# Performance work log

Measured on AMD Instinct MI355X. Metric: run time of the kernel, lower is better.

The kernel has to match this reference:

```python
import math
import jax
import jax.numpy as jnp
from jax import lax

D_MODEL = 1024
BATCH = 16
SEQ = 256
DEPTH = 1
DEC_BATCH = 8
DEC_SEQ = 4096
PAST_LEN = 512

GRID_W = 64
N_HEADS = 16
N_KV_HEADS = 4
HEAD_DIM = D_MODEL // N_HEADS
GQA_GROUP = N_HEADS // N_KV_HEADS
WINDOW = 128
BLOCK = 128
ROPE_BASE = 10000.0
D_HYENA = D_MODEL
HYENA_ORDER = 2
N_BANDS = 16
FILTER_EMB = 1 + 2 * N_BANDS
FILTER_WIDTH = 64
DECAY_MIN = math.log(100.0) / 1.5
DECAY_MAX = math.log(100.0) / 0.3
D_FF = 2816
N_MOD = 9
EPS = 1e-6
NEG_INF = -1e30

Q_COLS = N_HEADS * HEAD_DIM
KV_COLS = N_KV_HEADS * HEAD_DIM
HY_COLS = 3 * D_HYENA
GATE_COLS = 2 * D_MODEL
IN_COLS = Q_COLS + 2 * KV_COLS + HY_COLS + GATE_COLS
SPLIT_AT = (Q_COLS, Q_COLS + KV_COLS, Q_COLS + 2 * KV_COLS, Q_COLS + 2 * KV_COLS + HY_COLS)


def _rmsnorm(x, g):
    x32 = x.astype(jnp.float32)
    y = x32 * lax.rsqrt(jnp.mean(x32 * x32, axis=-1, keepdims=True) + EPS)
    return (y * g.astype(jnp.float32)).astype(x.dtype)


def _modulate(h, shift, scale):
    return h * (1.0 + scale) + shift


def _swiglu(h, w_gate_up, w_down):
    gate, up = jnp.split(h @ w_gate_up, 2, axis=-1)
    return (jax.nn.silu(gate) * up) @ w_down


def _axial_rope(x):
    n = x.shape[1]
    rows = n // GRID_W
    row = jnp.repeat(jnp.arange(rows), GRID_W)
    col = jnp.tile(jnp.arange(GRID_W), rows)
    n_freq = HEAD_DIM // 4
    inv = ROPE_BASE ** (-jnp.arange(n_freq, dtype=jnp.float32) / n_freq)

    def rot(xh, pos):
        ang = pos.astype(jnp.float32)[:, None] * inv[None, :]
        cos = jnp.cos(ang)[None, :, None, :]
        sin = jnp.sin(ang)[None, :, None, :]
        x1, x2 = jnp.split(xh.astype(jnp.float32), 2, axis=-1)
        return jnp.concatenate([x1 * cos - x2 * sin, x2 * cos + x1 * sin], axis=-1)

    xr, xc = jnp.split(x, 2, axis=-1)
    return jnp.concatenate([rot(xr, row), rot(xc, col)], axis=-1).astype(x.dtype)


def _attend(q, k, v, mask, sink):
    s = jnp.einsum('bqhgd,bkhd->bhgqk', q, k).astype(jnp.float32) * (1.0 / math.sqrt(HEAD_DIM))
    if mask is not None:
        s = jnp.where(mask, s, NEG_INF)
    sink_col = jnp.broadcast_to(sink.astype(jnp.float32).reshape(1, N_KV_HEADS, GQA_GROUP, 1, 1), s.shape[:-1] + (1,))
    p = jax.nn.softmax(jnp.concatenate([sink_col, s], axis=-1), axis=-1)[..., 1:]
    return jnp.einsum('bhgqk,bkhd->bqhgd', p.astype(v.dtype), v)


def _context_attention(q, k, v, sink):
    b, s_len = q.shape[:2]
    nb = s_len // BLOCK
    qb = q.reshape(b, nb, BLOCK, N_KV_HEADS, GQA_GROUP, HEAD_DIM)

    def block(i):
        qi = lax.dynamic_index_in_dim(qb, i, axis=1, keepdims=False)
        return _attend(qi, k, v, None, sink)

    o = lax.map(block, jnp.arange(nb))
    return jnp.moveaxis(o, 0, 1).reshape(b, s_len, Q_COLS)


def _latent_attention(q, k, v, ck, cv, sink):
    b, n = q.shape[:2]
    nb = n // BLOCK
    p_len = ck.shape[1]
    qb = q.reshape(b, nb, BLOCK, N_KV_HEADS, GQA_GROUP, HEAD_DIM)
    pad = ((0, 0), (BLOCK, BLOCK), (0, 0), (0, 0))
    kp = jnp.pad(k, pad)
    vp = jnp.pad(v, pad)
    ctx_mask = jnp.ones((BLOCK, p_len), dtype=bool)

    def block(i):
        qi = lax.dynamic_index_in_dim(qb, i, axis=1, keepdims=False)
        kw = lax.dynamic_slice_in_dim(kp, i * BLOCK, 3 * BLOCK, axis=1)
        vw = lax.dynamic_slice_in_dim(vp, i * BLOCK, 3 * BLOCK, axis=1)
        qpos = i * BLOCK + jnp.arange(BLOCK)
        kpos = (i - 1) * BLOCK + jnp.arange(3 * BLOCK)
        band = (jnp.abs(qpos[:, None] - kpos[None, :]) <= WINDOW) & (kpos[None, :] >= 0) & (kpos[None, :] < n)
        mask = jnp.concatenate([ctx_mask, band], axis=1)
        keys = jnp.concatenate([ck, kw], axis=1)
        vals = jnp.concatenate([cv, vw], axis=1)
        return _attend(qi, keys, vals, mask, sink)

    o = lax.map(block, jnp.arange(nb))
    return jnp.moveaxis(o, 0, 1).reshape(b, n, Q_COLS)


def _short_conv(u, w, bias):
    up = jnp.pad(u, ((0, 0), (1, 1), (0, 0)))
    return up[:, :-2] * w[0] + up[:, 1:-1] * w[1] + up[:, 2:] * w[2] + bias


def _hyena_filters_rfft(n, p):
    t = jnp.arange(n, dtype=jnp.float32) / max(n - 1, 1)
    bands = jnp.arange(1, N_BANDS + 1, dtype=jnp.float32)
    ang = 2.0 * math.pi * t[:, None] * bands[None, :]
    z = jnp.concatenate([t[:, None], jnp.cos(ang), jnp.sin(ang)], axis=-1)
    freq = p['filt_freq'].astype(jnp.float32)
    h = jnp.sin(freq * (z @ p['filt_w1'].astype(jnp.float32) + p['filt_b1'].astype(jnp.float32)))
    h = jnp.sin(freq * (h @ p['filt_w2'].astype(jnp.float32) + p['filt_b2'].astype(jnp.float32)))
    h = (h @ p['filt_w3'].astype(jnp.float32) + p['filt_b3'].astype(jnp.float32)).reshape(n, HYENA_ORDER, 2, D_HYENA)
    h = h * jnp.exp(-t[:, None, None, None] * jnp.abs(p['filt_decay'].astype(jnp.float32))[None])
    h = h / (jnp.sum(jnp.abs(h), axis=(0, 2), keepdims=True) + EPS)
    fwd = h[:, :, 0]
    bwd = h[:, :, 1]
    circ = jnp.concatenate([fwd, jnp.zeros_like(fwd[:1]), bwd[1:][::-1]], axis=0)
    return jnp.fft.rfft(circ, axis=0)


def _fftconv(z, kf, skip):
    n = z.shape[1]
    zf = jnp.fft.rfft(z, n=2 * n, axis=1)
    y = jnp.fft.irfft(zf * kf[None], n=2 * n, axis=1)[:, :n]
    return y + z * skip


def _hyena(u, p):
    n = u.shape[1]
    u32 = _short_conv(u, p['conv_w'], p['conv_b']).astype(jnp.float32)
    x1, x2, v = jnp.split(u32, 3, axis=-1)
    kf = _hyena_filters_rfft(n, p)
    skip = p['hyena_skip'].astype(jnp.float32)
    z = x1 * _fftconv(v, kf[:, 0], skip[0])
    z = x2 * _fftconv(z, kf[:, 1], skip[1])
    return z.astype(u.dtype)


def _layer(x, mod, p, ctx_kv):
    sh1, sc1, g1, sh2, sc2, g2, sh3, sc3, g3 = jnp.split(mod, N_MOD, axis=-1)
    h = _modulate(_rmsnorm(x, p['norm_ffn1']), sh1, sc1)
    x = x + 0.5 * g1 * _swiglu(h, p['ffn1_wi'], p['ffn1_wo'])

    h = _modulate(_rmsnorm(x, p['norm_mix']), sh2, sc2)
    b, n = h.shape[:2]
    q, k, v, hy_in, gates = jnp.split(h @ p['w_in'], SPLIT_AT, axis=-1)
    q = _rmsnorm(q.reshape(b, n, N_HEADS, HEAD_DIM), p['q_norm'])
    k = _rmsnorm(k.reshape(b, n, N_KV_HEADS, HEAD_DIM), p['k_norm'])
    v = v.reshape(b, n, N_KV_HEADS, HEAD_DIM)
    if ctx_kv is None:
        attn = _context_attention(q, k, v, p['attn_sink'])
        state = (k, v)
    else:
        attn = _latent_attention(_axial_rope(q), _axial_rope(k), v, ctx_kv[0], ctx_kv[1], p['attn_sink'])
        state = None
    hy = _hyena(hy_in, p)
    gate_a, gate_h = jnp.split(gates, 2, axis=-1)
    merged = jax.nn.sigmoid(gate_a) * (attn @ p['w_attn_branch']) + jax.nn.sigmoid(gate_h) * (hy @ p['w_hyena_branch'])
    x = x + g2 * (merged @ p['w_out'])

    h = _modulate(_rmsnorm(x, p['norm_ffn2']), sh3, sc3)
    x = x + 0.5 * g3 * _swiglu(h, p['ffn2_wi'], p['ffn2_wo'])
    return x, state


def _nrm(k, shape, scale=1.0):
    return scale * jax.random.normal(k, shape, jnp.float32)


def setup_inputs(seed: int = 0) -> dict:
    key = jax.random.key(seed)
    k = jax.random.split(key, 33)
    decay0 = jnp.broadcast_to(jnp.linspace(DECAY_MIN, DECAY_MAX, D_HYENA, dtype=jnp.float32), (DEPTH, HYENA_ORDER, 2, D_HYENA))
    return {
        'x_prompt': _nrm(k[0], (BATCH, SEQ, D_MODEL)),
        'x_sample': _nrm(k[1], (DEC_BATCH, DEC_SEQ, D_MODEL)),
        'cache_k': _nrm(k[2], (DEC_BATCH, DEPTH, PAST_LEN, N_KV_HEADS, HEAD_DIM)),
        'cache_v': _nrm(k[3], (DEC_BATCH, DEPTH, PAST_LEN, N_KV_HEADS, HEAD_DIM)),
        'c': _nrm(k[4], (DEC_BATCH, D_MODEL)),
        'c_ctx': _nrm(k[5], (D_MODEL,)),
        'w_mod': _nrm(k[6], (DEPTH, D_MODEL, N_MOD * D_MODEL), D_MODEL ** -0.5),
        'b_mod': _nrm(k[7], (DEPTH, N_MOD * D_MODEL), 0.02),
        'norm_ffn1': 1.0 + _nrm(k[8], (DEPTH, D_MODEL), 0.02),
        'ffn1_wi': _nrm(k[9], (DEPTH, D_MODEL, 2 * D_FF), D_MODEL ** -0.5),
        'ffn1_wo': _nrm(k[10], (DEPTH, D_FF, D_MODEL), D_FF ** -0.5),
        'norm_mix': 1.0 + _nrm(k[11], (DEPTH, D_MODEL), 0.02),
        'w_in': _nrm(k[12], (DEPTH, D_MODEL, IN_COLS), D_MODEL ** -0.5),
        'q_norm': 1.0 + _nrm(k[13], (DEPTH, HEAD_DIM), 0.02),
        'k_norm': 1.0 + _nrm(k[14], (DEPTH, HEAD_DIM), 0.02),
        'attn_sink': _nrm(k[15], (DEPTH, N_HEADS), 0.5),
        'conv_w': _nrm(k[16], (DEPTH, 3, HY_COLS), 3.0 ** -0.5),
        'conv_b': _nrm(k[17], (DEPTH, HY_COLS), 0.01),
        'filt_w1': _nrm(k[18], (DEPTH, FILTER_EMB, FILTER_WIDTH), FILTER_EMB ** -0.5),
        'filt_b1': _nrm(k[19], (DEPTH, FILTER_WIDTH), 0.02),
        'filt_w2': _nrm(k[20], (DEPTH, FILTER_WIDTH, FILTER_WIDTH), FILTER_WIDTH ** -0.5),
        'filt_b2': _nrm(k[21], (DEPTH, FILTER_WIDTH), 0.02),
        'filt_w3': _nrm(k[22], (DEPTH, FILTER_WIDTH, HYENA_ORDER * 2 * D_HYENA), FILTER_WIDTH ** -0.5),
        'filt_b3': _nrm(k[23], (DEPTH, HYENA_ORDER * 2 * D_HYENA), 0.02),
        'filt_freq': 1.0 + _nrm(k[24], (DEPTH, FILTER_WIDTH), 0.02),
        'filt_decay': decay0 + _nrm(k[25], (DEPTH, HYENA_ORDER, 2, D_HYENA), 0.1),
        'hyena_skip': _nrm(k[26], (DEPTH, HYENA_ORDER, D_HYENA), 0.1),
        'w_attn_branch': _nrm(k[27], (DEPTH, Q_COLS, D_MODEL), Q_COLS ** -0.5),
        'w_hyena_branch': _nrm(k[28], (DEPTH, D_HYENA, D_MODEL), D_HYENA ** -0.5),
        'w_out': _nrm(k[29], (DEPTH, D_MODEL, D_MODEL), D_MODEL ** -0.5),
        'norm_ffn2': 1.0 + _nrm(k[30], (DEPTH, D_MODEL), 0.02),
        'ffn2_wi': _nrm(k[31], (DEPTH, D_MODEL, 2 * D_FF), D_MODEL ** -0.5),
        'ffn2_wo': _nrm(k[32], (DEPTH, D_FF, D_MODEL), D_FF ** -0.5),
    }


def reference(x_prompt, x_sample, cache_k, cache_v, c, c_ctx, w_mod, b_mod, norm_ffn1, ffn1_wi, ffn1_wo,
              norm_mix, w_in, q_norm, k_norm, attn_sink, conv_w, conv_b, filt_w1, filt_b1, filt_w2, filt_b2,
              filt_w3, filt_b3, filt_freq, filt_decay, hyena_skip, w_attn_branch, w_hyena_branch, w_out,
              norm_ffn2, ffn2_wi, ffn2_wo):
    y_prompt = x_prompt
    y_sample = x_sample
    new_ks = []
    new_vs = []
    for l in range(DEPTH):
        p = {
            'norm_ffn1': norm_ffn1[l], 'ffn1_wi': ffn1_wi[l], 'ffn1_wo': ffn1_wo[l],
# ... rest of the reference not shown
```

## Files before the change

kernel.hip:

```cpp
#include <hip/hip_runtime.h>
#include <cstdio>
#include <cstdint>

#ifndef REPMASK
#define REPMASK 0
#endif
#ifndef DRY_AT
#define DRY_AT 0
#endif
#ifndef DRY_HY
#define DRY_HY 0
#endif
#ifndef DRY_NOCONV
#define DRY_NOCONV 0
#endif
#ifndef HY_FFT
#define HY_FFT 1
#endif
#ifndef FAST_ATTN
#define FAST_ATTN 1
#endif
#ifndef FAST_HYENA
#define FAST_HYENA 1
#endif
// ... 46 lines not shown
constexpr int NWAVES = 8, NTHR = 512;
constexpr int LDS_BYTES = 163840;

__device__ __forceinline__ unsigned f2bf(float f) { unsigned u = __builtin_bit_cast(unsigned, f); return (u + 0x7fffu + ((u >> 16) & 1u)) >> 16; }
__device__ __forceinline__ float bf2f(unsigned b) { return __builtin_bit_cast(float, b << 16); }
__device__ __forceinline__ unsigned pk2(float lo, float hi) { return f2bf(lo) | (f2bf(hi) << 16); }
__device__ __forceinline__ float sigmoidf_(float x) { return 1.0f / (1.0f + __expf(-x)); }
__device__ __forceinline__ float wave_sum(float v) {
#pragma unroll
    for (int o = 1; o < 64; o <<= 1) v += __shfl_xor(v, o);
    return v;
}
#define LDS_WAIT() asm volatile("s_waitcnt lgkmcnt(0)" ::: "memory")
#define VM_WAIT() asm volatile("s_waitcnt vmcnt(0)" ::: "memory")

__host__ __device__ __forceinline__ int map_swiglu(int n) { const int bj = n / DFF, j = n % DFF; return 256 * (j / 128) + 128 * bj + (j % 128); }
__host__ __device__ __forceinline__ int map_qkv(int n) {
    if (n < 1024) { const int h = n / 64, d = n % 64; return 256 * (h / 4) + 128 * (d / 32) + 32 * (h % 4) + (d % 32); }
    if (n < 1280) { const int h = (n - 1024) / 64, d = n % 64; return 1024 + 128 * (d / 32) + 32 * h + (d % 32); }
    return n;
}
__device__ __forceinline__ int mod_row(int m) { return m < NCTX ? 0 : 1 + ((m - NCTX) >> 12); }

struct Args { const float* in[33]; float* out; unsigned char* ws; int ph_lo, ph_hi, li, pad; };
struct Frame {
    LAS unsigned char* lds;
    int tid, lane, wave, G, bid;
    float* out; unsigned char* ws;
};
#define WSP(T, off) ((T*)(F.ws + (off)))
enum { I_XP = 0, I_XS, I_CK, I_CV, I_C, I_CCTX, I_WMOD, I_BMOD, I_NF1, I_WI1, I_WO1, I_NMIX, I_WIN, I_QN, I_KN, I_SINK, I_CW, I_CB, I_FW1, I_FB1, I_FW2, I_FB2, I_FW3, I_FB3,
       I_FFREQ, I_FDEC, I_HSKIP, I_WA, I_WH, I_WOUT, I_NF2, I_WI2, I_WO2 };

__device__ __forceinline__ void p0_mod(const Args& args, Frame& F) {
    LAS float* sv = (LAS float*)F.lds;
    LAS float* red = sv + 9 * 1024;
    bool have = false;
    for (int u = F.bid; u < MODW / 32; u += F.G) {
        if (!have) {
            for (int i = F.tid; i < 9 * 1024; i += NTHR) { const float c = (i < 1024) ? args.in[I_CCTX][i] : args.in[I_C][i - 1024]; sv[i] = c / (1.0f + __expf(-c)); }
            have = true; __syncthreads();
        }
        const int nn = F.tid & 31, kp = F.tid >> 5, n = u * 32 + nn;
        float acc[9];
#pragma unroll
        for (int i = 0; i < 9; ++i) acc[i] = 0.f;
        const float* w = args.in[I_WMOD] + (size_t)(kp * 64) * MODW + n;
#pragma unroll 1
        for (int k0 = 0; k0 < 64; k0 += 16) { float wv[16];
#pragma unroll
            for (int k = 0; k < 16; ++k) wv[k] = w[(size_t)(k0 + k) * MODW];
#pragma unroll
            for (int k = 0; k < 16; ++k)
#pragma unroll
                for (int i = 0; i < 9; ++i) acc[i] += sv[i * 1024 + kp * 64 + k0 + k] * wv[k]; }
#pragma unroll
        for (int i = 0; i < 9; ++i) red[(kp * 9 + i) * 32 + nn] = acc[i];
        __syncthreads();
        for (int e = F.tid; e < 9 * 32; e += NTHR) { const int i = e / 32, n2 = e % 32; float s = args.in[I_BMOD][u * 32 + n2];
#pragma unroll
            for (int k = 0; k < 16; ++k) s += red[(k * 9 + i) * 32 + n2];
            WSP(float, WS_MOD)[i * MODW + u * 32 + n2] = s; }
        __syncthreads();
    }
}
template <int MAP> __device__ __forceinline__ void transpose_item(const float* W, int ldw, int col0, int K, int ncols, bf16* WT, LAS float* scr, int item, int lane) {
    const int nblk = ncols / 32, kb = item / nblk, nb = item % nblk, k0 = 64 * kb, n0 = 32 * nb;
    float tv[32];
#pragma unroll
    for (int i = 0; i < 32; ++i) { const int kk = 2 * i + (lane >> 5); tv[i] = W[(size_t)(k0 + kk) * ldw + col0 + n0 + (lane & 31)]; }
#pragma unroll
    for (int i = 0; i < 32; ++i) { const int kk = 2 * i + (lane >> 5); scr[kk * 33 + (lane & 31)] = tv[i]; }
    LDS_WAIT(); asm volatile("" ::: "memory");
    const int c = lane & 7;
#pragma unroll
    for (int j = 0; j < 4; ++j) { const int n = (lane >> 3) + 8 * j; const LAS float* s = scr + (8 * c) * 33 + n;
        u32x4 o; o.x = pk2(s[0 * 33], s[1 * 33]); o.y = pk2(s[2 * 33], s[3 * 33]); o.z = pk2(s[4 * 33], s[5 * 33]); o.w = pk2(s[6 * 33], s[7 * 33]);
        const int nn = n0 + n, row = MAP == 1 ? map_swiglu(nn) : MAP == 2 ? map_qkv(nn) : nn;
        *(u32x4*)(WT + (size_t)row * K + k0 + 8 * c) = o; }
    LDS_WAIT(); asm volatile("" ::: "memory");
}
__device__ __forceinline__ void p0_weights(const Args& args, Frame& F) {
    LAS float* scr = (LAS float*)(F.lds + 65536 + F.wave * 8704);
    const int gw = F.bid * NWAVES + F.wave, NGW = F.G * NWAVES;
    constexpr int I_A = 16 * 176, I_B = 44 * 32, I_C3 = 16 * 48, I_D = 16 * 96, I_E = 16 * 64, I_S = 16 * 32;
    constexpr int NITEMS = 2 * I_A + 2 * I_B + I_C3 + I_D + I_E + 3 * I_S;
    for (int it = gw; it < NITEMS; it += NGW) {
        int r = it;
        if (r < I_A) { transpose_item<1>(args.in[I_WI1], 2 * DFF, 0, DM, 2 * DFF, WSP(bf16, WS_WI1), scr, r, F.lane); continue; } r -= I_A;
        if (r < I_A) { transpose_item<1>(args.in[I_WI2], 2 * DFF, 0, DM, 2 * DFF, WSP(bf16, WS_WI2), scr, r, F.lane); continue; } r -= I_A;
        if (r < I_B) { transpose_item<0>(args.in[I_WO1], DM, 0, DFF, DM, WSP(bf16, WS_WO1), scr, r, F.lane); continue; } r -= I_B;
        if (r < I_B) { transpose_item<0>(args.in[I_WO2], DM, 0, DFF, DM, WSP(bf16, WS_WO2), scr, r, F.lane); continue; } r -= I_B;
        if (r < I_C3) { transpose_item<2>(args.in[I_WIN], INCOLS, 0, DM, NQKV, WSP(bf16, WS_WQKV), scr, r, F.lane); continue; } r -= I_C3;
        if (r < I_D) { transpose_item<0>(args.in[I_WIN], INCOLS, NQKV, DM, NHY, WSP(bf16, WS_WHY), scr, r, F.lane); continue; } r -= I_D;
        if (r < I_E) { transpose_item<0>(args.in[I_WIN], INCOLS, NQKV + NHY, DM, NGATE, WSP(bf16, WS_WG), scr, r, F.lane); continue; } r -= I_E;
        if (r < I_S) { transpose_item<0>(args.in[I_WA], DM, 0, DM, DM, WSP(bf16, WS_WA), scr, r, F.lane); continue; } r -= I_S;
        if (r < I_S) { transpose_item<0>(args.in[I_WH], DM, 0, DM, DM, WSP(bf16, WS_WH), scr, r, F.lane); continue; } r -= I_S;
        transpose_item<0>(args.in[I_WOUT], DM, 0, DM, DM, WSP(bf16, WS_WOUT), scr, r, F.lane);
    }
}
__device__ __forceinline__ void p0_h2(const Args& args, Frame& F) {
    const int gw = F.bid * NWAVES + F.wave, NGW = F.G * NWAVES, lane = F.lane;
    const float* w1 = args.in[I_FW1]; const float* w2 = args.in[I_FW2];
    const float fr = args.in[I_FFREQ][lane], b1 = args.in[I_FB1][lane], b2 = args.in[I_FB2][lane];
    for (int row = gw; row < LSEQ + CSEQ; row += NGW) {
        const float tt = row < LSEQ ? (float)row / (float)(LSEQ - 1) : (float)(row - LSEQ) / (float)(CSEQ - 1);
        float zv = 0.f;
        if (lane == 0) zv = tt;
        else if (lane <= 16) zv = cosf(6.283185307179586f * tt * (float)lane);
        else if (lane <= 32) zv = sinf(6.283185307179586f * tt * (float)(lane - 16));
        float a = b1;
        for (int e = 0; e < FEMB; ++e) a += __shfl(zv, e) * w1[e * FW + lane];
        const float h1 = sinf(fr * a);
        float c = b2;
        for (int i = 0; i < FW; ++i) c += __shfl(h1, i) * w2[i * FW + lane];
        WSP(float, WS_H2)[row * FW + lane] = sinf(fr * c);
    }
}
__device__ __forceinline__ void norm_rows(const Args& args, Frame& F, int which, bf16* A) {
    const int gw = F.bid * NWAVES + F.wave, NGW = F.G * NWAVES;
    const float* g = args.in[which == 0 ? I_NF1 : which == 1 ? I_NMIX : I_NF2];
    const int sh_off = which * 3 * DM, sc_off = sh_off + DM;
    for (int m0 = gw; m0 < MTOK; m0 += 2 * NGW) {
        f32x4 v[2][4];
#pragma unroll
        for (int q = 0; q < 2; ++q) { const int m = m0 + q * NGW < MTOK ? m0 + q * NGW : m0;
            const float* xrow = which == 0 ? (m < NCTX ? args.in[I_XP] + (size_t)m * DM : args.in[I_XS] + (size_t)(m - NCTX) * DM) : F.out + (size_t)m * DM;
#pragma unroll
            for (int j = 0; j < 4; ++j) v[q][j] = *((const f32x4*)xrow + F.lane + 64 * j); }
#pragma unroll
        for (int q = 0; q < 2; ++q) { const int m = m0 + q * NGW; if (m >= MTOK) break;
            const float* mod = WSP(float, WS_MOD) + mod_row(m) * MODW;
            float s = 0.f;
#pragma unroll
            for (int j = 0; j < 4; ++j) s += (v[q][j].x * v[q][j].x + v[q][j].y * v[q][j].y) + (v[q][j].z * v[q][j].z + v[q][j].w * v[q][j].w);
// ... 13 lines not shown
    for (int m0 = gw; m0 < MTOK; m0 += 2 * NGW) {
        u32x4 p[2][2];
#pragma unroll
        for (int q = 0; q < 2; ++q)
#pragma unroll
            for (int j = 0; j < 2; ++j) p[q][j] = *(const u32x4*)(X + (size_t)(m0 + q * NGW < MTOK ? m0 + q * NGW : m0) * DM + 8 * F.lane + 512 * j);
#pragma unroll
        for (int q = 0; q < 2; ++q) { const int m = m0 + q * NGW; if (m >= MTOK) break;
            const float* mod = WSP(float, WS_MOD) + mod_row(m) * MODW;
            float v[2][8]; float s = 0.f;
#pragma unroll
            for (int j = 0; j < 2; ++j) { const u32x4 pp = p[q][j];
                v[j][0] = bf2f(pp.x & 0xffffu); v[j][1] = bf2f(pp.x >> 16); v[j][2] = bf2f(pp.y & 0xffffu); v[j][3] = bf2f(pp.y >> 16); v[j][4] = bf2f(pp.z & 0xffffu); v[j][5] = bf2f(pp.z >> 16); v[j][6] = bf2f(pp.w & 0xffffu); v[j][7] = bf2f(pp.w >> 16);
#pragma unroll
                for (int i = 0; i < 8; ++i) s += v[j][i] * v[j][i]; }
            const float rstd = 1.0f / sqrtf(wave_sum(s) * (1.0f / DM) + EPSF);
#pragma unroll
            for (int j = 0; j < 2; ++j) { const int c = 8 * F.lane + 512 * j; float y[8];
#pragma unroll
                for (int h = 0; h < 2; ++h) { const f32x4 gg = *(const f32x4*)(g + c + 4 * h), sc = *(const f32x4*)(mod + sc_off + c + 4 * h), sh = *(const f32x4*)(mod + sh_off + c + 4 * h);
#pragma unroll
                    for (int i = 0; i < 4; ++i) y[4 * h + i] = v[j][4 * h + i] * rstd * gg[i] * (sc[i] + 1.0f) + sh[i]; }
                u32x4 o; o.x = pk2(y[0], y[1]); o.y = pk2(y[2], y[3]); o.z = pk2(y[4], y[5]); o.w = pk2(y[6], y[7]);
                *(u32x4*)(A + (size_t)m * DM + c) = o; } }
    }
}
__device__ __forceinline__ void split_hl(const f32x4 a, const f32x4 b, bf16x8& hi, bf16x8& lo) {
    const float v[8] = {a.x, a.y, a.z, a.w, b.x, b.y, b.z, b.w}; unsigned h[8], l[8];
#pragma unroll
    for (int j = 0; j < 8; ++j) { h[j] = f2bf(v[j]); l[j] = f2bf(v[j] - bf2f(h[j])); }
    const u32x4 hv = {h[0] | (h[1] << 16), h[2] | (h[3] << 16), h[4] | (h[5] << 16), h[6] | (h[7] << 16)}, lv = {l[0] | (l[1] << 16), l[2] | (l[3] << 16), l[4] | (l[5] << 16), l[6] | (l[7] << 16)};
    hi = __builtin_bit_cast(bf16x8, hv); lo = __builtin_bit_cast(bf16x8, lv);
}
__device__ __forceinline__ void p1_taps(const Args& args, Frame& F) {
    LAS float* red = (LAS float*)F.lds;
    LAS bf16* stg = (LAS bf16*)(F.lds + 1024) + F.wave * (32 * 40);
    const float* w3 = args.in[I_FW3]; const float* b3 = args.in[I_FB3]; const float* dec = args.in[I_FDEC];
    const int lane = F.lane, r = lane & 31, hh = lane >> 5;
    for (int u = F.bid; u < 384; u += F.G) {
        const int ntype = u >= 256, uu = ntype ? u - 256 : u >> 1, half = ntype ? 0 : u & 1, o = (uu >> 6) & 1, c0 = (uu & 63) * 16;
        const int n = ntype ? CSEQ : LSEQ, off = n - 1;
        const int dir = r >> 4, c = c0 + (r & 15), col = o * 2048 + dir * 1024 + c;
        bf16x8 bh[4], bl[4];
#pragma unroll
        for (int kk = 0; kk < 4; ++kk) { const float* wp = w3 + (size_t)(16 * kk + 8 * hh) * 4096 + col;
            const f32x4 x0 = {wp[0], wp[4096], wp[2 * 4096], wp[3 * 4096]}, x1 = {wp[4 * 4096], wp[5 * 4096], wp[6 * 4096], wp[7 * 4096]};
            split_hl(x0, x1, bh[kk], bl[kk]); }
        const float bb = b3[col], dd = fabsf(dec[col]), rn = 1.0f / (float)(n - 1);
        const float* h2 = WSP(float, WS_H2) + (ntype ? LSEQ * FW : 0);
        bf16* G = ntype ? WSP(bf16, WS_TAPC) + (size_t)(o * 1024 + c0) * 512 : WSP(bf16, WS_TAPL) + (size_t)(o * 1024 + c0) * 8192;
        const int gstride = ntype ? 512 : 8192;
        float asum = 0.f;
        const int tile_lo = ntype ? 0 : half * 64, tile_hi = ntype ? 8 : tile_lo + 64;
        for (int tile = tile_lo + F.wave; tile < tile_hi; tile += NWAVES) {
            const int t0 = tile * 32;
            const f32x4* hr = (const f32x4*)(h2 + (size_t)(t0 + r) * FW + 8 * hh);
            f32x16 acc = {};
#pragma unroll
            for (int kk = 0; kk < 4; ++kk) { bf16x8 ah, al; split_hl(hr[4 * kk], hr[4 * kk + 1], ah, al);
                acc = __builtin_amdgcn_mfma_f32_32x32x16_bf16(ah, bh[kk], acc, 0, 0, 0);
                acc = __builtin_amdgcn_mfma_f32_32x32x16_bf16(al, bh[kk], acc, 0, 0, 0);
                acc = __builtin_amdgcn_mfma_f32_32x32x16_bf16(ah, bl[kk], acc, 0, 0, 0); }
#pragma unroll
            for (int q = 0; q < 16; ++q) { const int tr = (q & 3) + 8 * (q >> 2) + 4 * hh; const float a = (acc[q] + bb) * __expf(-(float)(t0 + tr) * rn * dd);
                asum += fabsf(a); stg[r * 40 + tr] = (bf16)f2bf(a); }
            LDS_WAIT(); asm volatile("" ::: "memory");
#pragma unroll 4
            for (int i = 0; i < 16; ++i) { const int cc = 2 * i + hh, cdir = cc >> 4, t = t0 + r; const bf16 v = stg[cc * 40 + r];
                bf16* Gc = G + (size_t)(cc & 15) * gstride;
                if (cdir == 0) Gc[off - t] = v; else if (t > 0) Gc[off + t] = v; }
            LDS_WAIT(); asm volatile("" ::: "memory");
        }
// ... 62 lines not shown
#pragma unroll 4
        for (int k0 = 0; k0 < DM; k0 += 16) { const bf16x8 a = *(const bf16x8*)(ap + k0);
            a0 = __builtin_amdgcn_mfma_f32_32x32x16_bf16(a, *(const bf16x8*)(bp0 + k0), a0, 0, 0, 0);
            a1 = __builtin_amdgcn_mfma_f32_32x32x16_bf16(a, *(const bf16x8*)(bp1 + k0), a1, 0, 0, 0); }
#pragma unroll
        for (int q = 0; q < 16; ++q) {
            const int row = tm * 32 + (q & 3) + 8 * (q >> 2) + 4 * hh;
            float lo = a0[q], hi = a1[q];
            const bool lat = row >= NCTX; const int t = (row - NCTX) & (LSEQ - 1), bl = (row - NCTX) >> 12;
            if (hd < 20) {
                float ss = lo * lo + hi * hi;
#pragma unroll
                for (int o = 1; o < 32; o <<= 1) ss += __shfl_xor(ss, o);
                const float rs = 1.0f / sqrtf(ss * (1.0f / 64.0f) + EPSF);
                lo *= rs * (hd < 16 ? qn_lo : kn_lo); hi *= rs * (hd < 16 ? qn_hi : kn_hi);
                if (!lat && hd >= 16) { F.out[OUT_NK + (size_t)row * KVW + (hd - 16) * 64 + r] = lo; F.out[OUT_NK + (size_t)row * KVW + (hd - 16) * 64 + 32 + r] = hi; }
                const float plo = __shfl_xor(lo, 16), phi = __shfl_xor(hi, 16);
                if (lat) {
                    const float angr = (float)(t >> 6) * invf, angc = (float)(t & 63) * invf;
                    const float cr = cosf(angr), sr = sinf(angr), cc = cosf(angc), sc = sinf(angc);
                    lo = (r & 16) ? lo * cr + plo * sr : lo * cr - plo * sr;
                    hi = (r & 16) ? hi * cc + phi * sc : hi * cc - phi * sc;
                }
            } else if (!lat) { F.out[OUT_NV + (size_t)row * KVW + (hd - 20) * 64 + r] = lo; F.out[OUT_NV + (size_t)row * KVW + (hd - 20) * 64 + 32 + r] = hi; }
            if (hd < 16) { bf16* Q = WSP(bf16, WS_Q) + (size_t)row * DM + hd * 64; Q[r] = (bf16)f2bf(lo * C2); Q[32 + r] = (bf16)f2bf(hi * C2); }
            else {
                const int kvh = (hd - 16) & 3; const bool isk = hd < 20;
                bf16* dst = lat ? WSP(bf16, isk ? WS_KL : WS_VL) + ((size_t)bl * KLROWS + PAST + t) * KVW : WSP(bf16, isk ? WS_KC : WS_VC) + (size_t)row * KVW;
                dst[kvh * 64 + r] = (bf16)f2bf(lo); dst[kvh * 64 + 32 + r] = (bf16)f2bf(hi);
            }
        }
    }
}
__device__ __forceinline__ void cache_rows(const Args& args, Frame& F) {
    const size_t gt = (size_t)F.bid * NTHR + F.tid, NGT = (size_t)F.G * NTHR;
    for (size_t i = gt; i < (size_t)8 * PAST * KVW / 4; i += NGT) {
        const size_t e = i * 4, bl = e / (PAST * KVW), rem = e % (PAST * KVW);
        const f32x4 k = *(const f32x4*)(args.in[I_CK] + e), v = *(const f32x4*)(args.in[I_CV] + e);
        u32x2 ko, vo; ko.x = pk2(k.x, k.y); ko.y = pk2(k.z, k.w); vo.x = pk2(v.x, v.y); vo.y = pk2(v.z, v.w);
        *(u32x2*)(WSP(bf16, WS_KL) + bl * KLROWS * KVW + rem) = ko; *(u32x2*)(WSP(bf16, WS_VL) + bl * KLROWS * KVW + rem) = vo;
    }
    for (size_t i = gt; i < (size_t)8 * KLPAD * KVW / 4; i += NGT) {
        const size_t e = i * 4, bl = e / (KLPAD * KVW), rem = e % (KLPAD * KVW);
        u32x2 z; z.x = 0; z.y = 0;
        *(u32x2*)(WSP(bf16, WS_KL) + (bl * KLROWS + PAST + LSEQ) * KVW + rem) = z; *(u32x2*)(WSP(bf16, WS_VL) + (bl * KLROWS + PAST + LSEQ) * KVW + rem) = z;
    }
}
struct EpiHyT { bf16* H; __device__ __forceinline__ void operator()(int row, int col, float v, float) const { H[(size_t)row * MTOK + col] = (bf16)f2bf(v); } };

__device__ __forceinline__ void attn_naive(const Args& args, Frame& F) {
    const size_t gt = (size_t)F.bid * NTHR + F.tid, NGT = (size_t)F.G * NTHR;
    for (size_t idx = gt; idx < (size_t)MTOK * NH; idx += NGT) {
        const int h = (int)(idx / MTOK), m = (int)(idx % MTOK), kvh = h >> 2;
        const bool lat = m >= NCTX; const int t = (m - NCTX) & (LSEQ - 1), bl = (m - NCTX) >> 12;
        bf16* qp = WSP(bf16, WS_Q) + (size_t)m * DM + h * 64;
        float q[64], o[64];
#pragma unroll
        for (int d = 0; d < 64; ++d) { q[d] = bf2f(qp[d]); o[d] = 0.f; }
        const bf16* kb; const bf16* vb; int k_lo, k_hi;
        if (lat) { kb = WSP(bf16, WS_KL) + (size_t)bl * KLROWS * KVW + kvh * 64; vb = WSP(bf16, WS_VL) + (size_t)bl * KLROWS * KVW + kvh * 64;
            const int a = t - WIN < 0 ? 0 : t - WIN, b = t + WIN > LSEQ - 1 ? LSEQ - 1 : t + WIN; k_lo = PAST + a; k_hi = PAST + b + 1; }
        else { const int bc = m >> 8; kb = WSP(bf16, WS_KC) + (size_t)bc * CSEQ * KVW + kvh * 64; vb = WSP(bf16, WS_VC) + (size_t)bc * CSEQ * KVW + kvh * 64; k_lo = 0; k_hi = CSEQ; }
        float mx = args.in[I_SINK][h] * 1.4426950408889634f, l = 1.0f;
        const int n1 = lat ? PAST : 0;
        for (int pass = 0; pass < 2; ++pass) {
            const int lo = pass == 0 ? 0 : k_lo, hi = pass == 0 ? n1 : k_hi;
            for (int kr = lo; kr < hi; ++kr) {
                const bf16* kp = kb + (size_t)kr * KVW; const bf16* vp = vb + (size_t)kr * KVW;
// ... 417 lines not shown
                LAS f32x2* xb = (LAS f32x2*)bufA;
                __syncthreads();
#pragma unroll
                for (int k = 0; k < 16; ++k) xb[k * 512 + tid] = (f32x2){d[k].x, d[k].y};
                __syncthreads();
                const int fbase = (tid >> 5) + 16 * ((tid >> 1) & 15) + 4096 * (tid & 1); const float sc = 0.5f / (float)N;
#pragma unroll
                for (int k = 0; k < 16; ++k) { const int f = fbase + 256 * k, fp = (N - f) & (N - 1), tp = 32 * (fp & 15) + 2 * ((fp >> 4) & 15) + (fp >> 12), kp = (fp >> 8) & 15;
                    const f32x2 xp = xb[kp * 512 + tp];
                    K[k] = (f32x2){(d[k].x + xp.x) * sc, (d[k].y - xp.y) * sc};
                    KS[k * 512 + tid] = (f32x2){(d[k].y + xp.y) * sc, (xp.x - d[k].x) * sc}; }
            } else {
                specmul(d, K);
                if (job == 4) {
#pragma unroll
                    for (int k = 0; k < 16; ++k) K[k] = KS[k * 512 + tid]; }
                rows_park(bufG, pg, tid);
                if (job == 8) pg = rows_issue(TAP + (size_t)cn * 8192 + 4096, TAP + (size_t)(1024 + cn) * 8192 + 4096, tid);
                inv(d, cx, bufA, bufB);
                const rsrc_t q0 = seq_rsrc((sweep ? r1 : r3) + o0, 8192), q1 = seq_rsrc((sweep ? r1 : r3) + o1, 8192);
#pragma unroll
                for (int j = 0; j < 8; ++j) { const int t = tid + 512 * j;
                    const float y0 = rows_sconv(pG, 1024 * j, wg0, wg1, wg2, bg) * d[j].x;
                    const float y1 = rows_sconv(pG, ROWB + 1024 * j, wg0, wg1, wg2, bg) * d[j].y;
                    unsigned yp; asm("v_cvt_pk_bf16_f32 %0, %1, %2" : "=v"(yp) : "v"(y0), "v"(y1));
                    if (!dry) { __builtin_amdgcn_raw_buffer_store_b16((short)(yp & 0xffffu), q0, 2 * t, 0, 0); __builtin_amdgcn_raw_buffer_store_b16((short)(yp >> 16), q1, 2 * t, 0, 0); } }
            }
        }
        __syncthreads();
    }
}
__device__ __forceinline__ void hy_transpose(const Args& args, Frame& F) {
    LAS unsigned char* tile = F.lds + F.wave * 8192;
    const int gw = F.bid * NWAVES + F.wave, NGW = F.G * NWAVES, lane = F.lane, ch8 = lane & 7, rq = lane >> 3;
    const bf16* src = WSP(bf16, WS_HYT); bf16* dst = WSP(bf16, WS_HYO);
    for (int it = gw; it < (1024 / 64) * (MTOK / 64); it += NGW) {
        const int cb = it % 16, mb = it / 16;
        u32x4 v[8];
#pragma unroll
        for (int i = 0; i < 8; ++i) v[i] = *(const u32x4*)(src + (size_t)(cb * 64 + rq + 8 * i) * MTOK + mb * 64 + ch8 * 8);
#pragma unroll
        for (int i = 0; i < 8; ++i) *(LAS u32x4*)(tile + (rq + 8 * i) * 128 + ((ch8 ^ i) * 16)) = v[i];
        LDS_WAIT(); asm volatile("" ::: "memory");
#pragma unroll
        for (int i = 0; i < 8; ++i) { const int tok = rq + 8 * i;
            unsigned short e[8];
#pragma unroll
            for (int j = 0; j < 8; ++j) e[j] = *(LAS const unsigned short*)(tile + (ch8 * 8 + j) * 128 + ((i ^ ch8) * 16) + (tok & 7) * 2);
            u32x4 o; o.x = e[0] | ((unsigned)e[1] << 16); o.y = e[2] | ((unsigned)e[3] << 16); o.z = e[4] | ((unsigned)e[5] << 16); o.w = e[6] | ((unsigned)e[7] << 16);
            *(u32x4*)(dst + (size_t)(mb * 64 + tok) * DM + cb * 64 + ch8 * 8) = o; }
        LDS_WAIT(); asm volatile("" ::: "memory");
    }
}
struct EpiGates { bf16* GA; bf16* GH; __device__ __forceinline__ void operator()(int row, int col, float v, float) const {
    const unsigned s = f2bf(sigmoidf_(v)); if (col < DM) GA[(size_t)row * DM + col] = (bf16)s; else GH[(size_t)row * DM + col - DM] = (bf16)s; } };
struct EpiMA { const bf16* GA; bf16* MA; __device__ __forceinline__ void operator()(int row, int col, float v, float) const { MA[(size_t)row * DM + col] = (bf16)f2bf(bf2f(GA[(size_t)row * DM + col]) * v); } };
struct EpiMerged { const bf16* GH; const bf16* MA; bf16* O; __device__ __forceinline__ void operator()(int row, int col, float v, float) const {
    O[(size_t)row * DM + col] = (bf16)f2bf(bf2f(MA[(size_t)row * DM + col]) + bf2f(GH[(size_t)row * DM + col]) * v); } };

namespace pg8 {
#define PG8_LAS __attribute__((address_space(3)))
typedef unsigned short bf16_t;
typedef short bf16x8 __attribute__((ext_vector_type(8)));
typedef float f32x4 __attribute__((ext_vector_type(4)));
typedef unsigned u32x4 __attribute__((ext_vector_type(4)));
constexpr int BM = 256, BK = 64, HALF = 128, HTB = HALF * BK * 2  , STAGE_BYTES = 8 * HTB, NXCD = 8, WGM = 8;
__host__ __device__ __forceinline__ int lds_byte(int r, int c) { const int st = (r >> 4) * 2 + (c >> 5), rr = r & 15, cc = c & 31, ob = rr * 64 + cc * 2; return st * 1024 + (ob ^ (((ob >> 9) & 1) << 5)); }
// ... 628 lines not shown
        } else {
            XB_SPIN(xb_ld(&bar[XB_XGEN(b.x)]) == gen, bar);
            __builtin_amdgcn_fence(__ATOMIC_ACQUIRE, "agent");
            asm volatile("s_waitcnt vmcnt(0)" ::: "memory");
        }
        b.st[2] = bk_ + 1u;
    }
    __syncthreads();
}

constexpr int NPHASE = 15;
constexpr int CW_BAR = 4096;
__global__ void __launch_bounds__(NTHR, 2) mega(Args args) {
    extern __shared__ __attribute__((aligned(16))) unsigned char lds[];
    Frame F;
    F.lds = (LAS unsigned char*)lds; F.tid = threadIdx.x; F.lane = F.tid & 63; F.wave = __builtin_amdgcn_readfirstlane(F.tid >> 6);
    F.G = gridDim.x; F.bid = blockIdx.x; F.out = args.out; F.ws = args.ws;
    volatile LAS unsigned* MISC = (volatile LAS unsigned*)(F.lds + LDS_BYTES - 64);
    if (F.tid < 16) MISC[F.tid] = 0u;
    __syncthreads();
    XcdBarrier bar; bar.bar = (unsigned*)(F.ws + WS_CTL) + CW_BAR; bar.x = 0; bar.st = nullptr;
    if (MK_ONE_LAUNCH) bar = xcd_barrier_post((unsigned*)(F.ws + WS_CTL) + CW_BAR, MISC + 8);
    const int lo = args.ph_lo, hi = args.ph_hi;
#define IN(k) (lo <= (k) && (k) < hi)
#define REP(k) for (int rep_ = 0; rep_ < 1 + (((REPMASK) >> (k)) & 1); ++rep_)
#define SEAM(k) do { if (IN(k) && IN((k) + 1)) xcd_barrier(bar); } while (0)
    const float* MOD = WSP(float, WS_MOD);
    typedef pg8::EpiResB3<0, false> EpiRes3In; typedef pg8::EpiResB3<1, false> EpiRes3Mid; typedef pg8::EpiResB3<1, true> EpiRes3Out;
    bf16* GA_ = (bf16*)F.out + (size_t)MTOK * DM;
    bf16* X1 = (bf16*)F.out; bf16* X2 = WSP(bf16, WS_A);
 typedef pg8::EpiGateMulF<false, 3> EpiMul; typedef pg8::EpiGateMulF<true, 3> EpiMulAdd;
#define GEMM_PHASE(EPI_T, Aptr, Bptr, M_, N_, K_, ...) do { pg8::Gemm g_{Aptr, Bptr, M_, N_, K_}; pg8::StaticOrder S_; S_.init(M_, N_, F.G, F.bid); \
        EPI_T E_{__VA_ARGS__}; pg8::gemm_phase<EPI_T, pg8::StaticOrder, true, true>(F.lds, g_, S_, E_); } while (0)
    if (IN(0)) REP(0) { p0_mod(args, F); __syncthreads(); p0_weights(args, F); p0_h2(args, F);
        for (int i = F.bid * NTHR + F.tid; i < 1024; i += F.G * NTHR) { const float ang = (float)(i >> 4) * powf(10000.0f, -(float)(i & 15) / 16.0f); WSP(float, WS_ROPE)[2 * i] = cosf(ang); WSP(float, WS_ROPE)[2 * i + 1] = sinf(ang); } } SEAM(0);
    if (IN(1)) REP(1) { norm_rows(args, F, 0, WSP(bf16, WS_A)); p1_taps(args, F); } SEAM(1);
#define GEMM_PHASE3(EPI_T, Aptr, Bptr, M_, N_, K_, ...) do { pg8::Gemm g_{Aptr, Bptr, M_, N_, K_}; pg8::StaticOrder S_; S_.init(M_, N_, F.G, F.bid, 192); \
        EPI_T E_{__VA_ARGS__}; pg8::gemm_phase<EPI_T, pg8::StaticOrder, true, true, 3>(F.lds, g_, S_, E_); } while (0)
#define FG(k) (((FASTMASK) >> (k)) & 1)
    if (IN(2)) REP(2) { if (FG(2)) GEMM_PHASE(pg8::EpiSwigluF, WSP(bf16, WS_A), WSP(bf16, WS_WI1), MTOK, 2 * DFF, DM, WSP(bf16, WS_U));
                 else sgemm<2>(args, F, WSP(bf16, WS_A), WSP(bf16, WS_WI1), MTOK, DFF, DM, RmGate{}, RmUp{}, EpiSwiglu{WSP(bf16, WS_U)}); } SEAM(2);
    if (IN(3)) REP(3) { GEMM_PHASE3(EpiRes3In, WSP(bf16, WS_U), WSP(bf16, WS_WO1), MTOK, DM, DFF, args.in[I_XP], args.in[I_XS], nullptr, X1, nullptr, MOD, 2 * DM, 0.5f); } SEAM(3);
    if (IN(4)) REP(4) { norm_rows_b(args, F, 1, X1, WSP(bf16, WS_A)); cache_rows(args, F); } SEAM(4);
    if (IN(5)) REP(5) { if (FG(5)) GEMM_PHASE(pg8::EpiQKVF, WSP(bf16, WS_A), WSP(bf16, WS_WQKV), MTOK, NQKV, DM, WSP(bf16, WS_Q), WSP(bf16, WS_KC), WSP(bf16, WS_KL), WSP(bf16, WS_VC), WSP(bf16, WS_VL),
                            F.out + OUT_NK, F.out + OUT_NV, args.in[I_QN], args.in[I_KN], WSP(float, WS_ROPE));
                 else qkv_naive(args, F);
                 if (FG(6)) GEMM_PHASE(pg8::EpiBf16P, WSP(bf16, WS_WHY), WSP(bf16, WS_A), NHY, MTOK, DM, WSP(bf16, WS_HYT), MTOK);
                 else sgemm<1>(args, F, WSP(bf16, WS_WHY), WSP(bf16, WS_A), NHY, MTOK, DM, RmId{}, RmId{}, EpiHyT{WSP(bf16, WS_HYT)}); } SEAM(5);
    if (IN(6)) {
#if FAST_ATTN
        if (DRY_AT) { attn_fast(args, F, lds, args.pad == 0); __syncthreads(); }
        attn_fast(args, F, lds); __syncthreads();
#else
        attn_naive(args, F);
#endif
#if FAST_HYENA
#if HY_FFT
        if (DRY_HY) { hyena_fft(args, F, args.pad == 0); __syncthreads(); hyena_fast<false>(args, F, args.pad == 0); }
#else
        if (DRY_HY) { hyena_fast<true>(args, F, args.pad == 0); hyena_fast<false>(args, F, args.pad == 0); }
#endif
#if HY_FFT
        hyena_fft(args, F); __syncthreads(); hyena_fast<false>(args, F);
#else
        hyena_fast<true>(args, F); hyena_fast<false>(args, F);
#endif
#else
        hyena_naive(args, F);
#endif
    } SEAM(6);
    if (IN(7)) REP(7) { hy_transpose(args, F); __syncthreads(); }
    if (IN(8)) REP(8) { if (FG(8)) GEMM_PHASE(pg8::EpiGatesF, WSP(bf16, WS_A), WSP(bf16, WS_WG), MTOK, NGATE, DM, GA_, WSP(bf16, WS_GH));
                 else sgemm<1>(args, F, WSP(bf16, WS_A), WSP(bf16, WS_WG), MTOK, NGATE, DM, RmId{}, RmId{}, EpiGates{GA_, WSP(bf16, WS_GH)}); } SEAM(8);
    if (IN(9)) REP(9) { if (FG(9)) GEMM_PHASE3(EpiMul, WSP(bf16, WS_Q), WSP(bf16, WS_WA), MTOK, DM, DM, GA_, nullptr, WSP(bf16, WS_MA));
                 else sgemm<1>(args, F, WSP(bf16, WS_Q), WSP(bf16, WS_WA), MTOK, DM, DM, RmId{}, RmId{}, EpiMA{GA_, WSP(bf16, WS_MA)}); }
    if (IN(10)) REP(10) { if (FG(10)) GEMM_PHASE3(EpiMulAdd, WSP(bf16, WS_HYO), WSP(bf16, WS_WH), MTOK, DM, DM, WSP(bf16, WS_GH), WSP(bf16, WS_MA), GA_);
                  else sgemm<1>(args, F, WSP(bf16, WS_HYO), WSP(bf16, WS_WH), MTOK, DM, DM, RmId{}, RmId{}, EpiMerged{WSP(bf16, WS_GH), WSP(bf16, WS_MA), GA_}); } SEAM(10);
    if (IN(11)) REP(11) { GEMM_PHASE3(EpiRes3Mid, GA_, WSP(bf16, WS_WOUT), MTOK, DM, DM, nullptr, nullptr, X1, X2, nullptr, MOD, 5 * DM, 1.0f); } SEAM(11);
    if (IN(12)) REP(12) { norm_rows_b(args, F, 2, X2, WSP(bf16, WS_A3)); } SEAM(12);
    if (IN(13)) REP(13) { if (FG(13)) GEMM_PHASE(pg8::EpiSwigluF, WSP(bf16, WS_A3), WSP(bf16, WS_WI2), MTOK, 2 * DFF, DM, WSP(bf16, WS_U));
                  else sgemm<2>(args, F, WSP(bf16, WS_A3), WSP(bf16, WS_WI2), MTOK, DFF, DM, RmGate{}, RmUp{}, EpiSwiglu{WSP(bf16, WS_U)}); } SEAM(13);
// ... 26 lines not shown
```

Measured before the change: 2.726 ms.

## Defer non-critical prep work into later GEMM phases on spare CUs

Phase 0 now transposes only the first SwiGLU weight and the first 64 modulation units. The remaining weight transposes, modulation rows, Hyena filter MLP, rope table, filter taps and KV-cache conversion move into the tails of later GEMM phases, run by blocks at index 96 and above. The aim is to shorten the serial prologue before the first GEMM and fill idle blocks during the GEMM phases, cutting time spent at barriers. It also changes the hy_transpose work split to use only the upper half of the blocks. The risk is that the deferred work extends those phases if the GEMM already occupies the high-index blocks, and the ordering must still give each consumer its data before it reads it.

```diff
diff --git a/kernel.hip b/kernel.hip
--- a/kernel.hip
+++ b/kernel.hip
@@ -102,11 +102,12 @@
 enum { I_XP = 0, I_XS, I_CK, I_CV, I_C, I_CCTX, I_WMOD, I_BMOD, I_NF1, I_WI1, I_WO1, I_NMIX, I_WIN, I_QN, I_KN, I_SINK, I_CW, I_CB, I_FW1, I_FB1, I_FW2, I_FB2, I_FW3, I_FB3,
        I_FFREQ, I_FDEC, I_HSKIP, I_WA, I_WH, I_WOUT, I_NF2, I_WI2, I_WO2 };
 
-__device__ __forceinline__ void p0_mod(const Args& args, Frame& F) {
+__device__ __forceinline__ void p0_mod(const Args& args, Frame& F, int u_lo, int u_hi, int cu0) {
     LAS float* sv = (LAS float*)F.lds;
     LAS float* red = sv + 9 * 1024;
     bool have = false;
-    for (int u = F.bid; u < MODW / 32; u += F.G) {
+    if (F.bid < cu0) return;
+    for (int u = u_lo + F.bid - cu0; u < u_hi; u += F.G - cu0) {
         if (!have) {
             for (int i = F.tid; i < 9 * 1024; i += NTHR) { const float c = (i < 1024) ? args.in[I_CCTX][i] : args.in[I_C][i - 1024]; sv[i] = c / (1.0f + __expf(-c)); }
             have = true; __syncthreads();
@@ -150,27 +151,29 @@
         *(u32x4*)(WT + (size_t)row * K + k0 + 8 * c) = o; }
     LDS_WAIT(); asm volatile("" ::: "memory");
 }
-__device__ __forceinline__ void p0_weights(const Args& args, Frame& F) {
+__device__ __forceinline__ void p0_weights(const Args& args, Frame& F, int part, int cu0) {
     LAS float* scr = (LAS float*)(F.lds + 65536 + F.wave * 8704);
-    const int gw = F.bid * NWAVES + F.wave, NGW = F.G * NWAVES;
+    if (F.bid < cu0) return;
+    const int gw = (F.bid - cu0) * NWAVES + F.wave, NGW = (F.G - cu0) * NWAVES;
     constexpr int I_A = 16 * 176, I_B = 44 * 32, I_C3 = 16 * 48, I_D = 16 * 96, I_E = 16 * 64, I_S = 16 * 32;
-    constexpr int NITEMS = 2 * I_A + 2 * I_B + I_C3 + I_D + I_E + 3 * I_S;
-    for (int it = gw; it < NITEMS; it += NGW) {
+    constexpr int NEARLY = I_A  , NITEMS = 2 * I_A + 2 * I_B + I_C3 + I_D + I_E + 3 * I_S;
+    for (int it = gw + (part ? NEARLY : 0); it < (part ? NITEMS : NEARLY); it += NGW) {
         int r = it;
         if (r < I_A) { transpose_item<1>(args.in[I_WI1], 2 * DFF, 0, DM, 2 * DFF, WSP(bf16, WS_WI1), scr, r, F.lane); continue; } r -= I_A;
-        if (r < I_A) { transpose_item<1>(args.in[I_WI2], 2 * DFF, 0, DM, 2 * DFF, WSP(bf16, WS_WI2), scr, r, F.lane); continue; } r -= I_A;
         if (r < I_B) { transpose_item<0>(args.in[I_WO1], DM, 0, DFF, DM, WSP(bf16, WS_WO1), scr, r, F.lane); continue; } r -= I_B;
-        if (r < I_B) { transpose_item<0>(args.in[I_WO2], DM, 0, DFF, DM, WSP(bf16, WS_WO2), scr, r, F.lane); continue; } r -= I_B;
         if (r < I_C3) { transpose_item<2>(args.in[I_WIN], INCOLS, 0, DM, NQKV, WSP(bf16, WS_WQKV), scr, r, F.lane); continue; } r -= I_C3;
         if (r < I_D) { transpose_item<0>(args.in[I_WIN], INCOLS, NQKV, DM, NHY, WSP(bf16, WS_WHY), scr, r, F.lane); continue; } r -= I_D;
+        if (r < I_A) { transpose_item<1>(args.in[I_WI2], 2 * DFF, 0, DM, 2 * DFF, WSP(bf16, WS_WI2), scr, r, F.lane); continue; } r -= I_A;
+        if (r < I_B) { transpose_item<0>(args.in[I_WO2], DM, 0, DFF, DM, WSP(bf16, WS_WO2), scr, r, F.lane); continue; } r -= I_B;
         if (r < I_E) { transpose_item<0>(args.in[I_WIN], INCOLS, NQKV + NHY, DM, NGATE, WSP(bf16, WS_WG), scr, r, F.lane); continue; } r -= I_E;
         if (r < I_S) { transpose_item<0>(args.in[I_WA], DM, 0, DM, DM, WSP(bf16, WS_WA), scr, r, F.lane); continue; } r -= I_S;
         if (r < I_S) { transpose_item<0>(args.in[I_WH], DM, 0, DM, DM, WSP(bf16, WS_WH), scr, r, F.lane); continue; } r -= I_S;
         transpose_item<0>(args.in[I_WOUT], DM, 0, DM, DM, WSP(bf16, WS_WOUT), scr, r, F.lane);
     }
 }
-__device__ __forceinline__ void p0_h2(const Args& args, Frame& F) {
-    const int gw = F.bid * NWAVES + F.wave, NGW = F.G * NWAVES, lane = F.lane;
+__device__ __forceinline__ void p0_h2(const Args& args, Frame& F, int cu0) {
+    if (F.bid < cu0) return;
+    const int gw = (F.bid - cu0) * NWAVES + F.wave, NGW = (F.G - cu0) * NWAVES, lane = F.lane;
     const float* w1 = args.in[I_FW1]; const float* w2 = args.in[I_FW2];
     const float fr = args.in[I_FFREQ][lane], b1 = args.in[I_FB1][lane], b2 = args.in[I_FB2][lane];
     for (int row = gw; row < LSEQ + CSEQ; row += NGW) {
@@ -250,12 +253,13 @@
     const u32x4 hv = {h[0] | (h[1] << 16), h[2] | (h[3] << 16), h[4] | (h[5] << 16), h[6] | (h[7] << 16)}, lv = {l[0] | (l[1] << 16), l[2] | (l[3] << 16), l[4] | (l[5] << 16), l[6] | (l[7] << 16)};
     hi = __builtin_bit_cast(bf16x8, hv); lo = __builtin_bit_cast(bf16x8, lv);
 }
-__device__ __forceinline__ void p1_taps(const Args& args, Frame& F) {
+__device__ __forceinline__ void p1_taps(const Args& args, Frame& F, int cu0) {
     LAS float* red = (LAS float*)F.lds;
     LAS bf16* stg = (LAS bf16*)(F.lds + 1024) + F.wave * (32 * 40);
     const float* w3 = args.in[I_FW3]; const float* b3 = args.in[I_FB3]; const float* dec = args.in[I_FDEC];
     const int lane = F.lane, r = lane & 31, hh = lane >> 5;
-    for (int u = F.bid; u < 384; u += F.G) {
+    if (F.bid < cu0) return;
+    for (int u = F.bid - cu0; u < 384; u += F.G - cu0) {
         const int ntype = u >= 256, uu = ntype ? u - 256 : u >> 1, half = ntype ? 0 : u & 1, o = (uu >> 6) & 1, c0 = (uu & 63) * 16;
         const int n = ntype ? CSEQ : LSEQ, off = n - 1;
         const int dir = r >> 4, c = c0 + (r & 15), col = o * 2048 + dir * 1024 + c;
@@ -384,8 +388,9 @@
         }
     }
 }
-__device__ __forceinline__ void cache_rows(const Args& args, Frame& F) {
-    const size_t gt = (size_t)F.bid * NTHR + F.tid, NGT = (size_t)F.G * NTHR;
+__device__ __forceinline__ void cache_rows(const Args& args, Frame& F, int cu0) {
+    if (F.bid < cu0) return;
+    const size_t gt = (size_t)(F.bid - cu0) * NTHR + F.tid, NGT = (size_t)(F.G - cu0) * NTHR;
     for (size_t i = gt; i < (size_t)8 * PAST * KVW / 4; i += NGT) {
         const size_t e = i * 4, bl = e / (PAST * KVW), rem = e % (PAST * KVW);
         const f32x4 k = *(const f32x4*)(args.in[I_CK] + e), v = *(const f32x4*)(args.in[I_CV] + e);
@@ -869,7 +874,8 @@
 }
 __device__ __forceinline__ void hy_transpose(const Args& args, Frame& F) {
     LAS unsigned char* tile = F.lds + F.wave * 8192;
-    const int gw = F.bid * NWAVES + F.wave, NGW = F.G * NWAVES, lane = F.lane, ch8 = lane & 7, rq = lane >> 3;
+    const int h0 = F.G / 2; if (F.bid < h0) return;
+    const int gw = (F.bid - h0) * NWAVES + F.wave, NGW = (F.G - h0) * NWAVES, lane = F.lane, ch8 = lane & 7, rq = lane >> 3;
     const bf16* src = WSP(bf16, WS_HYT); bf16* dst = WSP(bf16, WS_HYO);
     for (int it = gw; it < (1024 / 64) * (MTOK / 64); it += NGW) {
         const int cb = it % 16, mb = it / 16;
@@ -1564,21 +1570,27 @@
  typedef pg8::EpiGateMulF<false, 3> EpiMul; typedef pg8::EpiGateMulF<true, 3> EpiMulAdd;
 #define GEMM_PHASE(EPI_T, Aptr, Bptr, M_, N_, K_, ...) do { pg8::Gemm g_{Aptr, Bptr, M_, N_, K_}; pg8::StaticOrder S_; S_.init(M_, N_, F.G, F.bid); \
         EPI_T E_{__VA_ARGS__}; pg8::gemm_phase<EPI_T, pg8::StaticOrder, true, true>(F.lds, g_, S_, E_); } while (0)
-    if (IN(0)) REP(0) { p0_mod(args, F); __syncthreads(); p0_weights(args, F); p0_h2(args, F);
-        for (int i = F.bid * NTHR + F.tid; i < 1024; i += F.G * NTHR) { const float ang = (float)(i >> 4) * powf(10000.0f, -(float)(i & 15) / 16.0f); WSP(float, WS_ROPE)[2 * i] = cosf(ang); WSP(float, WS_ROPE)[2 * i + 1] = sinf(ang); } } SEAM(0);
-    if (IN(1)) REP(1) { norm_rows(args, F, 0, WSP(bf16, WS_A)); p1_taps(args, F); } SEAM(1);
+    if (IN(0)) REP(0) { p0_mod(args, F, 0, 64, 0); __syncthreads(); p0_weights(args, F, 0, 0); }
+    SEAM(0);
+    if (IN(1)) REP(1) { norm_rows(args, F, 0, WSP(bf16, WS_A)); } SEAM(1);
 #define GEMM_PHASE3(EPI_T, Aptr, Bptr, M_, N_, K_, ...) do { pg8::Gemm g_{Aptr, Bptr, M_, N_, K_}; pg8::StaticOrder S_; S_.init(M_, N_, F.G, F.bid, 192); \
         EPI_T E_{__VA_ARGS__}; pg8::gemm_phase<EPI_T, pg8::StaticOrder, true, true, 3>(F.lds, g_, S_, E_); } while (0)
 #define FG(k) (((FASTMASK) >> (k)) & 1)
     if (IN(2)) REP(2) { if (FG(2)) GEMM_PHASE(pg8::EpiSwigluF, WSP(bf16, WS_A), WSP(bf16, WS_WI1), MTOK, 2 * DFF, DM, WSP(bf16, WS_U));
-                 else sgemm<2>(args, F, WSP(bf16, WS_A), WSP(bf16, WS_WI1), MTOK, DFF, DM, RmGate{}, RmUp{}, EpiSwiglu{WSP(bf16, WS_U)}); } SEAM(2);
+                 else sgemm<2>(args, F, WSP(bf16, WS_A), WSP(bf16, WS_WI1), MTOK, DFF, DM, RmGate{}, RmUp{}, EpiSwiglu{WSP(bf16, WS_U)}); }
+    if (IN(2)) { __syncthreads(); const int c0_ = F.G > 96 ? 96 : 0; p0_weights(args, F, 1, c0_); __syncthreads(); p0_mod(args, F, 64, MODW / 32, c0_); p0_h2(args, F, c0_);
+        if (F.bid >= c0_) for (int i = (F.bid - c0_) * NTHR + F.tid; i < 1024; i += (F.G - c0_) * NTHR) { const float ang = (float)(i >> 4) * powf(10000.0f, -(float)(i & 15) / 16.0f); WSP(float, WS_ROPE)[2 * i] = cosf(ang); WSP(float, WS_ROPE)[2 * i + 1] = sinf(ang); } }
+    SEAM(2);
     if (IN(3)) REP(3) { GEMM_PHASE3(EpiRes3In, WSP(bf16, WS_U), WSP(bf16, WS_WO1), MTOK, DM, DFF, args.in[I_XP], args.in[I_XS], nullptr, X1, nullptr, MOD, 2 * DM, 0.5f); } SEAM(3);
-    if (IN(4)) REP(4) { norm_rows_b(args, F, 1, X1, WSP(bf16, WS_A)); cache_rows(args, F); } SEAM(4);
+    if (IN(4)) REP(4) { norm_rows_b(args, F, 1, X1, WSP(bf16, WS_A)); } SEAM(4);
     if (IN(5)) REP(5) { if (FG(5)) GEMM_PHASE(pg8::EpiQKVF, WSP(bf16, WS_A), WSP(bf16, WS_WQKV), MTOK, NQKV, DM, WSP(bf16, WS_Q), WSP(bf16, WS_KC), WSP(bf16, WS_KL), WSP(bf16, WS_VC), WSP(bf16, WS_VL),
                             F.out + OUT_NK, F.out + OUT_NV, args.in[I_QN], args.in[I_KN], WSP(float, WS_ROPE));
                  else qkv_naive(args, F);
                  if (FG(6)) GEMM_PHASE(pg8::EpiBf16P, WSP(bf16, WS_WHY), WSP(bf16, WS_A), NHY, MTOK, DM, WSP(bf16, WS_HYT), MTOK);
-                 else sgemm<1>(args, F, WSP(bf16, WS_WHY), WSP(bf16, WS_A), NHY, MTOK, DM, RmId{}, RmId{}, EpiHyT{WSP(bf16, WS_HYT)}); } SEAM(5);
+                 else sgemm<1>(args, F, WSP(bf16, WS_WHY), WSP(bf16, WS_A), NHY, MTOK, DM, RmId{}, RmId{}, EpiHyT{WSP(bf16, WS_HYT)}); }
+    if (IN(5)) { __syncthreads(); const int c0_ = F.G > 96 ? 96 : 0;
+                 p1_taps(args, F, c0_); cache_rows(args, F, c0_); }
+    SEAM(5);
     if (IN(6)) {
 #if FAST_ATTN
         if (DRY_AT) { attn_fast(args, F, lds, args.pad == 0); __syncthreads(); }
```

Result: no change. 2.692 ms (median of 2 runs) (-1.3%).
